# Optimization experiments

Hardware: AMD Instinct MI355X
Metric: run time of the kernel (lower is better)

The kernel has to match this reference:

```python
"""Hybrid bidirectional encoder block (1 layer): parallel gated token mixers + conv-gated MLP.

Input  x: (BATCH, SEQ, D_MODEL) float32.  Output: (BATCH, SEQ, D_MODEL).
Token-mixer sub-layer (sandwich RMSNorm):
  h = RMSNorm(x); z = h @ W_in  (one combined projection, columns split among
  attention q/k/v heads, short-conv u/B/C channels and the two branch gates)
  A: GQA, per-head RMS-normalised q/k, 2-D axial rotary (row = t // GRID_W,
     col = t % GRID_W), bidirectional, swept in 128-query blocks -> P_a -> D_MODEL
  B: short gated conv  B * dwconv3(C * u) -> P_b -> D_MODEL
  merge = sigmoid(g_a) * A + sigmoid(g_b) * B ; out = RMSNorm(merge @ W_out)
Channel-mixer sub-layer (sandwich RMSNorm): GLU MLP with centred depthwise
width-3 conv on the gate path before GELU.
"""
import jax, jax.numpy as jnp
from jax import lax
import numpy as np

D_MODEL = 1024
BATCH = 16
SEQ = 2048
DEPTH = 1

N_HEADS = 8
N_KV_HEADS = 2
HEAD_DIM = 128
Q_BLOCK = 128
GRID_W = 64
ROPE_THETA = 10000.0
AXIS_ROPE_DIM = HEAD_DIM // 2
D_CONV = D_MODEL
CONV_W = 3
D_FF = 2816
EPS = 1e-6
Q_W = N_HEADS * HEAD_DIM
KV_W = N_KV_HEADS * HEAD_DIM
IN_COLS = Q_W + 2 * KV_W + 3 * D_CONV + 2 * D_MODEL


def rmsnorm(x, g):
    xf = x.astype(jnp.float32)
    y = xf * lax.rsqrt(jnp.mean(xf * xf, axis=-1, keepdims=True) + EPS)
    return (y * g.astype(jnp.float32)).astype(x.dtype)


def dwconv3(x, w):
    xp = jnp.pad(x, ((0, 0), (1, 1), (0, 0)))
    return xp[:, :-2] * w[0] + xp[:, 1:-1] * w[1] + xp[:, 2:] * w[2]


def rope_tables(pos):
    half = AXIS_ROPE_DIM // 2
    freqs = ROPE_THETA ** (-jnp.arange(half, dtype=jnp.float32) / half)
    ang = pos[:, None] * freqs[None, :]
    ang = jnp.concatenate([ang, ang], axis=-1)
    return jnp.cos(ang), jnp.sin(ang)


def apply_rot(x, cos, sin):
    d = x.shape[-1] // 2
    rot = jnp.concatenate([-x[..., d:], x[..., :d]], axis=-1)
    c = cos[:, None, :].astype(x.dtype)
    s = sin[:, None, :].astype(x.dtype)
    return x * c + rot * s


def rope2d(x, tabs):
    cos_r, sin_r, cos_c, sin_c = tabs
    xr = apply_rot(x[..., :AXIS_ROPE_DIM], cos_r, sin_r)
    xc = apply_rot(x[..., AXIS_ROPE_DIM:], cos_c, sin_c)
    return jnp.concatenate([xr, xc], axis=-1)


def blocked_gqa(q, k, v):
    B, S = q.shape[0], q.shape[1]
    nblk = S // Q_BLOCK
    G = N_HEADS // N_KV_HEADS
    scale = HEAD_DIM ** -0.5
    qb = q.reshape(B, nblk, Q_BLOCK, N_KV_HEADS, G, HEAD_DIM).transpose(1, 0, 3, 4, 2, 5)
    kt = k.transpose(0, 2, 1, 3)
    vt = v.transpose(0, 2, 1, 3)

    def one_block(qblk):
        s = jnp.einsum('bkgqd,bksd->bkgqs', qblk, kt, preferred_element_type=jnp.float32) * scale
        p = jax.nn.softmax(s, axis=-1)
        return jnp.einsum('bkgqs,bksd->bkgqd', p.astype(vt.dtype), vt)

    o = lax.map(one_block, qb)
    return o.transpose(1, 0, 4, 2, 3, 5).reshape(B, S, N_HEADS * HEAD_DIM)


def mixer_sublayer(x, tabs, pre_g, w_in, gate_b, q_norm_g, k_norm_g, conv_w,
                   w_attn_proj, w_conv_proj, w_out, post_g):
    B, S, _ = x.shape
    h = rmsnorm(x, pre_g)
    z = h @ w_in
    splits = np.cumsum([Q_W, KV_W, KV_W, D_CONV, D_CONV, D_CONV, D_MODEL]).tolist()
    q, k, v, u, b_gate, c_gate, ga, gb = jnp.split(z, splits, axis=-1)
    q = rmsnorm(q.reshape(B, S, N_HEADS, HEAD_DIM), q_norm_g)
    k = rmsnorm(k.reshape(B, S, N_KV_HEADS, HEAD_DIM), k_norm_g)
    v = v.reshape(B, S, N_KV_HEADS, HEAD_DIM)
    q = rope2d(q, tabs)
    k = rope2d(k, tabs)
    y_a = blocked_gqa(q, k, v) @ w_attn_proj
    y_b = (b_gate * dwconv3(c_gate * u, conv_w)) @ w_conv_proj
    g_a = jax.nn.sigmoid(ga + gate_b[:D_MODEL])
    g_b = jax.nn.sigmoid(gb + gate_b[D_MODEL:])
    out = (g_a * y_a + g_b * y_b) @ w_out
    return rmsnorm(out, post_g)


def ffn_sublayer(x, pre_g, w_up, conv_w, w_down, post_g):
    h = rmsnorm(x, pre_g)
    up = h @ w_up
    a, b = jnp.split(up, 2, axis=-1)
    hidden = jax.nn.gelu(dwconv3(a, conv_w), approximate=True) * b
    return rmsnorm(hidden @ w_down, post_g)


def setup_inputs(seed: int = 0) -> dict:
    key = jax.random.key(seed)
    ks = jax.random.split(key, 16)
    nrm = lambda k, shape, s: jax.random.normal(k, shape, jnp.float32) * s
    gain = lambda k, n: 1.0 + nrm(k, (DEPTH, n), 0.02)
    return {
        "x": nrm(ks[0], (BATCH, SEQ, D_MODEL), 1.0),
        "mix_pre_g": gain(ks[1], D_MODEL),
        "w_in": nrm(ks[2], (DEPTH, D_MODEL, IN_COLS), D_MODEL ** -0.5),
        "gate_b": nrm(ks[3], (DEPTH, 2 * D_MODEL), 0.01),
        "q_norm_g": gain(ks[4], HEAD_DIM),
        "k_norm_g": gain(ks[5], HEAD_DIM),
        "mix_conv_w": nrm(ks[6], (DEPTH, CONV_W, D_CONV), CONV_W ** -0.5),
        "w_attn_proj": nrm(ks[7], (DEPTH, Q_W, D_MODEL), Q_W ** -0.5),
        "w_conv_proj": nrm(ks[8], (DEPTH, D_CONV, D_MODEL), D_CONV ** -0.5),
        "w_out": nrm(ks[9], (DEPTH, D_MODEL, D_MODEL), D_MODEL ** -0.5),
        "mix_post_g": gain(ks[10], D_MODEL),
        "ffn_pre_g": gain(ks[11], D_MODEL),
        "w_up": nrm(ks[12], (DEPTH, D_MODEL, 2 * D_FF), D_MODEL ** -0.5),
        "ffn_conv_w": nrm(ks[13], (DEPTH, CONV_W, D_FF), CONV_W ** -0.5),
        "w_down": nrm(ks[14], (DEPTH, D_FF, D_MODEL), D_FF ** -0.5),
        "ffn_post_g": gain(ks[15], D_MODEL),
    }


def reference(x, mix_pre_g, w_in, gate_b, q_norm_g, k_norm_g, mix_conv_w,
              w_attn_proj, w_conv_proj, w_out, mix_post_g, ffn_pre_g, w_up,
              ffn_conv_w, w_down, ffn_post_g):
    S = x.shape[1]
    ROWS = S // GRID_W
    rows, cols = jnp.meshgrid(jnp.arange(ROWS), jnp.arange(GRID_W), indexing='ij')
    row_pos = rows.reshape(-1).astype(jnp.float32)
    col_pos = cols.reshape(-1).astype(jnp.float32)
    cos_r, sin_r = rope_tables(row_pos)
    cos_c, sin_c = rope_tables(col_pos)
    tabs = (cos_r, sin_r, cos_c, sin_c)
    for l in range(DEPTH):
        x = x + mixer_sublayer(x, tabs, mix_pre_g[l], w_in[l], gate_b[l], q_norm_g[l],
                               k_norm_g[l], mix_conv_w[l], w_attn_proj[l], w_conv_proj[l],
                               w_out[l], mix_post_g[l])
        x = x + ffn_sublayer(x, ffn_pre_g[l], w_up[l], ffn_conv_w[l], w_down[l], ffn_post_g[l])
    return x
```

## Files before the change

### kernel.hip

```cpp
#include <hip/hip_runtime.h>
#include <hip/hip_cooperative_groups.h>
#include <cstdio>
#include <cstdint>
namespace cg = cooperative_groups;

constexpr int DM = 1024, NBATCH = 16, SEQ = 2048, MTOK = NBATCH * SEQ;
constexpr int NH = 8, NKV = 2, HD = 128, DFF = 2816, INC = 6656;
constexpr float RMS_EPS = 1e-6f;

namespace pg8 {
#define PG8_LAS __attribute__((address_space(3)))
typedef unsigned short bf16_t;
typedef short bf16x8 __attribute__((ext_vector_type(8)));
typedef float f32x4 __attribute__((ext_vector_type(4)));
typedef unsigned u32x4 __attribute__((ext_vector_type(4)));
constexpr int BM = 256, BK = 64, HALF = 128, HTB = HALF * BK * 2  , STAGE_BYTES = 8 * HTB, NXCD = 8, WGM = 8;

__host__ __device__ __forceinline__ int lds_byte(int r, int c) { const int st = (r >> 4) * 2 + (c >> 5), rr = r & 15, cc = c & 31, ob = rr * 64 + cc * 2; return st * 1024 + (ob ^ (((ob >> 9) & 1) << 5)); }
__host__ __device__ __forceinline__ void stage_rc(int b, int& R, int& C) { const int st = b / 1024, sb = b % 1024, swz = sb ^ (((sb >> 9) & 1) << 5); R = (st >> 1) * 16 + swz / 64; C = (st & 1) * 32 + (swz % 64) / 2; }
__host__ __device__ __forceinline__ int perm32(int rho) { const int n = rho >> 4, i = rho & 15; return 8 * (i >> 2) + 4 * n + (i & 3); }

struct Unit { int pm, pn; };
struct Gemm { const bf16_t* A; const bf16_t* Bt; int M, N, K; };

// ... 197 lines not shown
                for (int bj = 0; bj < 2; ++bj) { float b8[8]; unpack8(*(const u32x4*)(gb + off + bj * HALF), b8);
                    const f32x4 v0 = acc[ai][bj][m][0], v1 = acc[ai][bj][m][1];
                    u32x4 w; w.x = cvt_pk_bf16(v0[0] * b8[0], v0[1] * b8[1]); w.y = cvt_pk_bf16(v0[2] * b8[2], v0[3] * b8[3]); w.z = cvt_pk_bf16(v1[0] * b8[4], v1[1] * b8[5]); w.w = cvt_pk_bf16(v1[2] * b8[6], v1[3] * b8[7]);
                    *(u32x4*)(out + off + bj * HALF) = w; } }
    }
};
struct EpiF32 {
    static constexpr bool PERM = false, HAS_MID = false; static constexpr int MID_T = 0;
    float* out; int ldc;
    __device__ __forceinline__ void mid(f32x4 (&)[2][2][4][2], const Unit&, int, int, int, int) const {}
    __device__ __forceinline__ void operator()(f32x4 (&acc)[2][2][4][2], const Unit& u, int wr, int wc, int fr, int fq) const {
        const int row0 = u.pm * BM + wr * 64 + fr, col0 = u.pn * BM + wc * 32 + 4 * fq;
#pragma unroll
        for (int ai = 0; ai < 2; ++ai)
#pragma unroll
            for (int m = 0; m < 4; ++m) { float* rowp = out + (size_t)(row0 + ai * HALF + m * 16) * ldc + col0;
#pragma unroll
                for (int bj = 0; bj < 2; ++bj)
#pragma unroll
                    for (int n = 0; n < 2; ++n) *(f32x4*)(rowp + bj * HALF + n * 16) = acc[ai][bj][m][n]; }
    }
};
struct EpiBf {
    static constexpr bool PERM = true, HAS_MID = false; static constexpr int MID_T = 0;
    bf16_t* out; int ldc;
    __device__ __forceinline__ void mid(f32x4 (&)[2][2][4][2], const Unit&, int, int, int, int) const {}
    __device__ __forceinline__ void operator()(f32x4 (&acc)[2][2][4][2], const Unit& u, int wr, int wc, int fr, int fq) const {
        const int row0 = u.pm * BM + wr * 64 + fr, col0 = u.pn * BM + wc * 32 + 8 * fq;
#pragma unroll
        for (int ai = 0; ai < 2; ++ai)
#pragma unroll
            for (int m = 0; m < 4; ++m) { bf16_t* rowp = out + (size_t)(row0 + ai * HALF + m * 16) * ldc + col0;
#pragma unroll
                for (int bj = 0; bj < 2; ++bj) { const f32x4 v0 = acc[ai][bj][m][0], v1 = acc[ai][bj][m][1];
                    u32x4 w; w.x = cvt_pk_bf16(v0[0], v0[1]); w.y = cvt_pk_bf16(v0[2], v0[3]); w.z = cvt_pk_bf16(v1[0], v1[1]); w.w = cvt_pk_bf16(v1[2], v1[3]);
                    *(u32x4*)(rowp + bj * HALF) = w; } }
    }
};
struct EpiUp {
    static constexpr bool PERM = true, HAS_MID = false; static constexpr int MID_T = 0;
    bf16_t* upa; bf16_t* upb;
    __device__ __forceinline__ void mid(f32x4 (&)[2][2][4][2], const Unit&, int, int, int, int) const {}
    __device__ __forceinline__ void operator()(f32x4 (&acc)[2][2][4][2], const Unit& u, int wr, int wc, int fr, int fq) const {
        const int pn = u.pn; bf16_t* base = pn < 11 ? upa : upb; const int colt = (pn < 11 ? pn : pn - 11) * 256;
        const int row0 = u.pm * BM + wr * 64 + fr, col0 = colt + wc * 32 + 8 * fq;
#pragma unroll
        for (int ai = 0; ai < 2; ++ai)
#pragma unroll
            for (int m = 0; m < 4; ++m) { bf16_t* rowp = base + (size_t)(row0 + ai * HALF + m * 16) * DFF + col0;
#pragma unroll
                for (int bj = 0; bj < 2; ++bj) { const f32x4 v0 = acc[ai][bj][m][0], v1 = acc[ai][bj][m][1];
                    u32x4 w; w.x = cvt_pk_bf16(v0[0], v0[1]); w.y = cvt_pk_bf16(v0[2], v0[3]); w.z = cvt_pk_bf16(v1[0], v1[1]); w.w = cvt_pk_bf16(v1[2], v1[3]);
                    *(u32x4*)(rowp + bj * HALF) = w; } }
    }
};
}

namespace attn {
typedef unsigned short bf16;
constexpr int D = 128, NW = 8, QBLK = 32, KVBLK = 64;
constexpr float SCALE = 0.088388347648318440f;
constexpr float THR = 8.f;
constexpr int LDQ = 2048, LDK = 256, LDO = 2048;
constexpr size_t SHM_V = KVBLK * D * 2, SHM_K = KVBLK * D * 2, SHM_ATTN = 2 * SHM_V + 2 * SHM_K + NW * 64 * 4;
using bf16x8 = __attribute__((ext_vector_type(8))) short;
using s16x4  = __attribute__((ext_vector_type(4))) short;
using f32x16 = __attribute__((ext_vector_type(16))) float;
using f32x4  = __attribute__((ext_vector_type(4))) float;
using u32x4  = __attribute__((ext_vector_type(4))) unsigned;
#define KSWZ(row, colB) ((row) * 256 + ((colB) ^ (((row) & 7) << 4)))
#define SBAR() __builtin_amdgcn_sched_barrier(0)
__device__ __forceinline__ int crow(int r, int hi) { return (r & 3) + 8 * (r >> 2) + 4 * hi; }
__device__ __forceinline__ unsigned cvtpk(float lo, float hi) { unsigned r; asm volatile("v_cvt_pk_bf16_f32 %0, %1, %2" : "=v"(r) : "v"(lo), "v"(hi)); return r; }
__device__ __forceinline__ bf16x8 ld8(const bf16* p) { return *reinterpret_cast<const bf16x8*>(p); }

__device__ __forceinline__ void partialSM(f32x16& p0, f32x16& p1, float& m_reg, float& mn, float& alpha) {
  constexpr float C = SCALE * 1.4426950408889634f;
  float pmax = p0[0]; for (int r = 1; r < 16; ++r) pmax = fmaxf(pmax, p0[r]); for (int r = 0; r < 16; ++r) pmax = fmaxf(pmax, p1[r]);
  { auto rr = __builtin_amdgcn_permlane32_swap(__float_as_uint(pmax), __float_as_uint(pmax), false, false);
    pmax = fmaxf(__uint_as_float(rr[0]), __uint_as_float(rr[1])); }
  if (__builtin_expect(__all(pmax - m_reg <= THR / SCALE), 1)) { mn = m_reg; alpha = 1.f; }
  else { mn = fmaxf(m_reg, pmax); alpha = __builtin_amdgcn_exp2f((m_reg - mn) * C); m_reg = mn; }
  float mnC = -mn * C;
  for (int r = 0; r < 16; ++r) p0[r] = fmaf(p0[r], C, mnC); for (int r = 0; r < 16; ++r) p1[r] = fmaf(p1[r], C, mnC);
  for (int r = 0; r < 16; ++r) p0[r] = __builtin_amdgcn_exp2f(p0[r]);
}
__device__ __forceinline__ void finishSM(f32x16& p0, f32x16& p1, float alpha, float& l_reg, bf16x8& pa0, bf16x8& pa1, bf16x8& pa2, bf16x8& pa3) {
  for (int r = 0; r < 16; ++r) p1[r] = __builtin_amdgcn_exp2f(p1[r]);
  float ps = 0; for (int r = 0; r < 16; ++r) ps += p0[r]; for (int r = 0; r < 16; ++r) ps += p1[r];
  { auto rr = __builtin_amdgcn_permlane32_swap(__float_as_uint(ps), __float_as_uint(ps), false, false);
    ps = __uint_as_float(rr[0]) + __uint_as_float(rr[1]); }
  l_reg = l_reg * alpha + ps;
#define PK4(P, BASE, OUT) do { unsigned a0 = cvtpk(P[BASE + 0], P[BASE + 1]), a1 = cvtpk(P[BASE + 2], P[BASE + 3]);   \
    unsigned b0 = cvtpk(P[BASE + 4], P[BASE + 5]), b1 = cvtpk(P[BASE + 6], P[BASE + 7]);                              \
    auto r0 = __builtin_amdgcn_permlane32_swap(a0, b0, false, false); auto r1 = __builtin_amdgcn_permlane32_swap(a1, b1, false, false); \
    u32x4 w = {r0[0], r1[0], r0[1], r1[1]}; OUT = *reinterpret_cast<bf16x8*>(&w); } while (0)
  PK4(p0, 0, pa0); PK4(p0, 8, pa1); PK4(p1, 0, pa2); PK4(p1, 8, pa3);
#undef PK4
}
__device__ __forceinline__ void qkt(f32x16& p0, f32x16& p1, const bf16* Ks, const bf16x8* qr, int r32, int hi) {
  p0 = f32x16{}; p1 = f32x16{};
  for (int d0 = 0; d0 < 8; ++d0) { int cb = (d0 * 16 + hi * 8) * 2;
    bf16x8 b0 = *reinterpret_cast<const bf16x8*>((const char*)Ks + KSWZ(r32, cb));
    bf16x8 b1 = *reinterpret_cast<const bf16x8*>((const char*)Ks + KSWZ(32 + r32, cb));
    p0 = __builtin_amdgcn_mfma_f32_32x32x16_bf16(b0, qr[d0], p0, 0, 0, 0);
    p1 = __builtin_amdgcn_mfma_f32_32x32x16_bf16(b1, qr[d0], p1, 0, 0, 0); }
// ... 77 lines not shown
    __syncthreads(); SWAIT(); SWRITE(0, SE);
    RESC(alB); __syncthreads();
    SBAR(); qkt(pA0, pA1, K_lds, qr, r32, hi);
    finishSM(pB0, pB1, alB, l_reg, pa0, pa1, pa2, pa3); SBAR();
    if (j + 3 < NT) SLOAD(SE, (j + 3) * KVBLK); SBAR();
    pv_d0(o, vb0 + (int)SHM_V, pa0, pa1, pa2, pa3); partialSM(pA0, pA1, m_reg, mnA, alA);
    __syncthreads(); SWAIT(); SWRITE(1, SO);
    RESC(alA); __syncthreads();
  }
  SBAR(); qkt(pB0, pB1, (bf16*)((char*)K_lds + SHM_K), qr, r32, hi);
  finishSM(pA0, pA1, alA, l_reg, pa0, pa1, pa2, pa3); SBAR();
  pv_d0(o, vb0, pa0, pa1, pa2, pa3); partialSM(pB0, pB1, m_reg, mnB, alB);
  __syncthreads(); RESC(alB);
  finishSM(pB0, pB1, alB, l_reg, pa0, pa1, pa2, pa3); SBAR();
  pv_d0(o, vb0 + (int)SHM_V, pa0, pa1, pa2, pa3);
  if (hi == 0) li_l[r32] = l_reg; asm volatile("s_waitcnt lgkmcnt(0)" ::: "memory");
  float rli[16];
#pragma unroll
  for (int r = 0; r < 16; ++r) rli[r] = __builtin_amdgcn_rcpf(li_l[crow(r, hi)]);
  __syncthreads();
  { int sb = wid * 8192 + hi * 1024 + r32 * 2; asm volatile("" : "+v"(sb));
    char* stg = lds + sb;
#pragma unroll
    for (int r = 0; r < 16; ++r) {
#pragma unroll
      for (int d0 = 0; d0 < 4; ++d0) *(bf16*)(stg + ((r & 3) + 8 * (r >> 2)) * 256 + d0 * 64) = (bf16)(cvtpk(o[d0][r] * rli[r], 0.f) & 0xffffu); }
    asm volatile("s_waitcnt lgkmcnt(0)" ::: "memory");
    int rb = wid * 8192 + (lane >> 4) * 256 + (lane & 15) * 16; asm volatile("" : "+v"(rb));
    bf16* Ow = Ob + (long)(wid * QBLK + (lane >> 4)) * LDO + (lane & 15) * 8;
#pragma unroll
    for (int i = 0; i < 8; ++i) { const u32x4 v = *(const u32x4*)(lds + rb + i * 1024); *(u32x4*)(Ow + (long)(i * 4) * LDO) = v; } }
  __syncthreads();
#undef SLOAD
#undef SWRITE
#undef SWAIT
#undef RESC
}
#undef KSWZ
#undef SBAR
}

#define LAS __attribute__((address_space(3)))
typedef unsigned short bf16;
typedef unsigned v4u __attribute__((ext_vector_type(4)));
typedef float f32x4 __attribute__((ext_vector_type(4)));
constexpr size_t MiB = 1u << 20;
constexpr size_t WS_WIN = 0, WS_WCAT = 13 * MiB, WS_WOUT = 17 * MiB, WS_WUP = 19 * MiB, WS_WDOWN = 30 * MiB, WS_ROPE = 36 * MiB;
constexpr size_t WS_BAR = 36 * MiB + 65536;
constexpr size_t WS_XN = 40 * MiB;
constexpr size_t WS_ACAT = 104 * MiB;
constexpr size_t WS_K = 232 * MiB, WS_V = 248 * MiB;
constexpr size_t WS_U = 264 * MiB, WS_CG = 328 * MiB;
constexpr size_t WS_OUT = 264 * MiB;
constexpr size_t WS_UPA = 104 * MiB, WS_UPB = 280 * MiB;
constexpr size_t WS_DOWN = 104 * MiB;
constexpr size_t WS_END = 456 * MiB;
constexpr int LDS_BYTES = 131072 + 8192, LDS_CTL = 131072 + 4096;
constexpr int NPHASE = 11;

__device__ __forceinline__ unsigned pk2(float lo, float hi) { return pg8::cvt_pk_bf16(lo, hi); }
__device__ __forceinline__ float wave_sum(float v) {
#pragma unroll
    for (int o = 1; o < 64; o <<= 1) v += __shfl_xor(v, o);
    return v;
}
__device__ __forceinline__ void p0_transpose_item(const float* W, int N, bf16* WT, int ldwt, int koff, LAS float* scr, int item, int lane) {
    const int nblk = N / 64, kb = item / nblk, nb = item % nblk, k0 = 64 * kb, n0 = 64 * nb;
    f32x4 v[16];
#pragma unroll
    for (int i = 0; i < 16; ++i) v[i] = *(const f32x4*)(W + (size_t)(k0 + i * 4 + (lane >> 4)) * N + n0 + (lane & 15) * 4);
#pragma unroll
    for (int i = 0; i < 16; ++i) { LAS float* d = scr + (i * 4 + (lane >> 4)) * 65 + (lane & 15) * 4; d[0] = v[i].x; d[1] = v[i].y; d[2] = v[i].z; d[3] = v[i].w; }
    asm volatile("s_waitcnt lgkmcnt(0)" ::: "memory");
    const int c = lane & 7;
#pragma unroll
    for (int j = 0; j < 8; ++j) { const int n = (lane >> 3) + 8 * j; const LAS float* s = scr + (8 * c) * 65 + n;
        v4u o; o.x = pk2(s[0 * 65], s[1 * 65]); o.y = pk2(s[2 * 65], s[3 * 65]); o.z = pk2(s[4 * 65], s[5 * 65]); o.w = pk2(s[6 * 65], s[7 * 65]);
        *(v4u*)(WT + (size_t)(n0 + n) * ldwt + koff + k0 + 8 * c) = o; }
    asm volatile("s_waitcnt lgkmcnt(0)" ::: "memory");
}
__device__ __forceinline__ void ld8bf(const bf16* p, float (&f)[8]) { pg8::unpack8(*(const v4u*)p, f); }
__device__ __forceinline__ void st8bf(bf16* p, const float (&f)[8]) { *(v4u*)p = pg8::pack8(f); }
__device__ __forceinline__ f32x4 bf4(unsigned long long w) { const unsigned lo = (unsigned)w, hi = (unsigned)(w >> 32); return (f32x4){__uint_as_float(lo << 16), __uint_as_float(lo & 0xffff0000u), __uint_as_float(hi << 16), __uint_as_float(hi & 0xffff0000u)}; }
__device__ __forceinline__ float gelu_tanh(float v) {
    const float u = 0.7978845608028654f * (v + 0.044715f * v * v * v);
    return v * __builtin_amdgcn_rcpf(1.0f + __builtin_amdgcn_exp2f(-2.0f * 1.4426950408889634f * u));
}

#define GAS __attribute__((address_space(1)))
#define XB_TMO      128
#define XB_XCNT(j)  (256  + 64 * (j))
#define XB_XSUB(j)  (1280 + 64 * (j))
#define XB_XGEN(j)  (2304 + 64 * (j))
#define XB_TOP      3328
#define XB_TOPGEN   3392
#define XCD_BAR_WORDS 3456
#define XB_SPIN_CAP (1u << 18)

__device__ __forceinline__ unsigned xb_ld(unsigned* p)              { return __hip_atomic_load(p, __ATOMIC_RELAXED, __HIP_MEMORY_SCOPE_AGENT); }
__device__ __forceinline__ unsigned xb_add(unsigned* p, unsigned v) { return __hip_atomic_fetch_add(p, v, __ATOMIC_RELAXED, __HIP_MEMORY_SCOPE_AGENT); }
__device__ __forceinline__ unsigned xb_xcc_id() { return (unsigned)__builtin_amdgcn_s_getreg((3 << 11) | 20) & 0xFu; }
#define XB_SPIN(cond, bar) do { unsigned _sp = 0; while (cond) { __builtin_amdgcn_s_sleep(1); \
    if ((++_sp & 255u) == 0u) { if (xb_ld(&(bar)[XB_TMO])) break; if (_sp > XB_SPIN_CAP) { atomicAdd(&(bar)[XB_TMO], 1u); break; } } } } while (0)

struct XcdBarrier {
    unsigned* bar; unsigned x;
    volatile LAS unsigned* st;
};

__device__ __forceinline__ XcdBarrier xcd_barrier_post(unsigned* bar, volatile LAS unsigned* st) {
    XcdBarrier b; b.bar = bar; b.x = xb_xcc_id(); b.st = st;
    if (threadIdx.x == 0) (void)xb_add(&bar[XB_XCNT(b.x)], 1u);
    return b;
}
__device__ __forceinline__ void xcd_barrier_complete(unsigned* bar, unsigned x, unsigned& nloc, unsigned& nx) {
    const unsigned G = gridDim.x * gridDim.y * gridDim.z;
    unsigned sum, cnt, mine, sp = 0u;
    for (;;) {
        sum = 0u; cnt = 0u; mine = 0u;
#pragma unroll
        for (unsigned j = 0; j < 16; ++j) { const unsigned c = xb_ld(&bar[XB_XCNT(j)]); sum += c; cnt += (c > 0u) ? 1u : 0u; mine = (j == x) ? c : mine; }
        if (sum == G) break;
        __builtin_amdgcn_s_sleep(1);
        if ((++sp & 255u) == 0u) { if (xb_ld(&bar[XB_TMO])) break; if (sp > XB_SPIN_CAP) { atomicAdd(&bar[XB_TMO], 1u); break; } }
    }
    nloc = mine > 0u ? mine : 1u; nx = cnt > 0u ? cnt : 1u;
}

__device__ __forceinline__ void xcd_barrier(const XcdBarrier& b) {
    asm volatile("s_waitcnt vmcnt(0)" ::: "memory");
    __syncthreads();
    if (threadIdx.x == 0) {
        unsigned* bar = b.bar;
        __builtin_amdgcn_s_waitcnt(0);
        unsigned nloc = b.st[0], nx = b.st[1];
        if (nloc == 0u) { xcd_barrier_complete(bar, b.x, nloc, nx); b.st[0] = nloc; b.st[1] = nx; }
        const unsigned old = xb_add(&bar[XB_XSUB(b.x)], 1u);
        const unsigned gen = old / nloc;
        if (old + 1u == (gen + 1u) * nloc) {
            __builtin_amdgcn_fence(__ATOMIC_RELEASE, "agent");
            asm volatile("s_waitcnt vmcnt(0)" ::: "memory");
            const unsigned og = xb_add(&bar[XB_TOP], 1u);
            const unsigned tg = og / nx;
            if (og + 1u == (tg + 1u) * nx) xb_add(&bar[XB_TOPGEN], 1u);
            else XB_SPIN(xb_ld(&bar[XB_TOPGEN]) == tg, bar);
            __builtin_amdgcn_fence(__ATOMIC_ACQUIRE, "agent");
            xb_add(&bar[XB_XGEN(b.x)], 1u);
            asm volatile("s_waitcnt vmcnt(0)" ::: "memory");
        } else {
            XB_SPIN(xb_ld(&bar[XB_XGEN(b.x)]) == gen, bar);
            __builtin_amdgcn_fence(__ATOMIC_ACQUIRE, "agent");
            asm volatile("s_waitcnt vmcnt(0)" ::: "memory");
        }
    }
    __syncthreads();
}

struct Args { const float* in[16]; float* out; unsigned char* ws; int ph_lo, ph_hi; };

__global__ void __launch_bounds__(512, 2) mk_fwd(Args a) {
    extern __shared__ __attribute__((aligned(16))) unsigned char lds[];
    cg::grid_group grid = cg::this_grid();
    const int tid = threadIdx.x, lane = tid & 63, wave = __builtin_amdgcn_readfirstlane(tid >> 6);
    const int G = gridDim.x, bx = blockIdx.x;
    const int vcu = (G % 8 == 0) ? (bx % 8) * (G / 8) + bx / 8 : bx;
    const int gw = vcu * 8 + wave, NGW = G * 8;
    const int gtid = vcu * 512 + tid, NGT = G * 512;
    unsigned char* ws = a.ws;
    const float* x = a.in[0]; const float* mix_pre_g = a.in[1]; const float* w_in = a.in[2]; const float* gate_b = a.in[3];
    const float* q_norm_g = a.in[4]; const float* k_norm_g = a.in[5]; const float* mix_conv_w = a.in[6]; const float* w_attn_proj = a.in[7];
    const float* w_conv_proj = a.in[8]; const float* w_out = a.in[9]; const float* mix_post_g = a.in[10]; const float* ffn_pre_g = a.in[11];
    const float* w_up = a.in[12]; const float* ffn_conv_w = a.in[13]; const float* w_down = a.in[14]; const float* ffn_post_g = a.in[15];
    float* out = a.out;
    bf16* WinT = (bf16*)(ws + WS_WIN); bf16* WcatT = (bf16*)(ws + WS_WCAT); bf16* WoutT = (bf16*)(ws + WS_WOUT); bf16* WupT = (bf16*)(ws + WS_WUP); bf16* WdownT = (bf16*)(ws + WS_WDOWN);
    float* rope = (float*)(ws + WS_ROPE);
    bf16* XN = (bf16*)(ws + WS_XN); bf16* ACAT = (bf16*)(ws + WS_ACAT); bf16* KB = (bf16*)(ws + WS_K); bf16* VB = (bf16*)(ws + WS_V);
    bf16* UB = (bf16*)(ws + WS_U); bf16* CGB = (bf16*)(ws + WS_CG); bf16* GA = (bf16*)out; bf16* GB = (bf16*)out + (size_t)MTOK * DM;
    bf16* OUTB = (bf16*)(ws + WS_OUT); bf16* UPA = (bf16*)(ws + WS_UPA); bf16* UPB = (bf16*)(ws + WS_UPB); bf16* DOWNB = (bf16*)(ws + WS_DOWN);
    const int lo = a.ph_lo, hi = a.ph_hi;
#ifndef PHMASK
#define PHMASK 0x7ff
#endif
#define IN(k) (((PHMASK >> (k)) & 1) && lo <= (k) && (k) < hi)
#define SEAM(k) do { xcd_barrier(bar); } while (0)
    LAS unsigned char* ldsl = (LAS unsigned char*)lds;
    if (tid < 64) ((LAS unsigned*)(ldsl + LDS_CTL))[tid] = 0u;
    __syncthreads();
    unsigned* barw = (unsigned*)(ws + WS_BAR);
    const XcdBarrier bar = xcd_barrier_post(barw, (volatile LAS unsigned*)(ldsl + LDS_CTL + 32));
    if (a.ph_hi < 0) grid.sync();

    if (IN(0)) {
        LAS float* scr = (LAS float*)(ldsl + wave * 16640);
        constexpr int I_IN = 16 * (INC / 64), I_SQ = 16 * 16, I_UP = 16 * (2 * DFF / 64), I_DN = (DFF / 64) * 16;
        constexpr int NITEMS = I_IN + 3 * I_SQ + I_UP + I_DN;
        for (int it = gw; it < NITEMS; it += NGW) {
            int r = it;
            if (r < I_IN) { p0_transpose_item(w_in, INC, WinT, 1024, 0, scr, r, lane); continue; } r -= I_IN;
            if (r < I_SQ) { p0_transpose_item(w_attn_proj, DM, WcatT, 2048, 0, scr, r, lane); continue; } r -= I_SQ;
            if (r < I_SQ) { p0_transpose_item(w_conv_proj, DM, WcatT, 2048, 1024, scr, r, lane); continue; } r -= I_SQ;
            if (r < I_SQ) { p0_transpose_item(w_out, DM, WoutT, 1024, 0, scr, r, lane); continue; } r -= I_SQ;
            if (r < I_UP) { p0_transpose_item(w_up, 2 * DFF, WupT, 1024, 0, scr, r, lane); continue; } r -= I_UP;
            p0_transpose_item(w_down, DM, WdownT, DFF, 0, scr, r, lane);
        }
        for (int e = gtid; e < 64 * 32; e += NGT) { const int pos = e >> 5, f = e & 31;
            const float freq = __builtin_amdgcn_exp2f(-(float)f * (13.287712379549449f / 32.0f));
            const float rev = (float)pos * freq * 0.15915494309189535f;
            rope[2 * e] = __builtin_amdgcn_cosf(rev); rope[2 * e + 1] = __builtin_amdgcn_sinf(rev); }
        f32x4 g[4];
#pragma unroll
        for (int j = 0; j < 4; ++j) g[j] = ((const f32x4*)mix_pre_g)[lane + 64 * j];
        for (int m = gw; m < MTOK; m += 2 * NGW) {
            const int m2 = m + NGW; const bool has2 = m2 < MTOK;
            const f32x4* xr = (const f32x4*)(x + (size_t)m * DM) + lane; const f32x4* xr2 = (const f32x4*)(x + (size_t)(has2 ? m2 : m) * DM) + lane; f32x4 v[4], u[4]; float s = 0.f, s2 = 0.f;
#pragma unroll
            for (int j = 0; j < 4; ++j) { v[j] = xr[64 * j]; u[j] = xr2[64 * j]; }
#pragma unroll
            for (int j = 0; j < 4; ++j) { s += (v[j].x * v[j].x + v[j].y * v[j].y) + (v[j].z * v[j].z + v[j].w * v[j].w); s2 += (u[j].x * u[j].x + u[j].y * u[j].y) + (u[j].z * u[j].z + u[j].w * u[j].w); }
            const float rs = 1.0f / sqrtf(wave_sum(s) * (1.0f / DM) + RMS_EPS), rs2 = 1.0f / sqrtf(wave_sum(s2) * (1.0f / DM) + RMS_EPS);
            unsigned long long* o8 = (unsigned long long*)(XN + (size_t)m * DM) + lane;
#pragma unroll
            for (int j = 0; j < 4; ++j) { const f32x4 y = v[j] * rs * g[j]; o8[64 * j] = (unsigned long long)pk2(y.x, y.y) | ((unsigned long long)pk2(y.z, y.w) << 32); }
            if (has2) { unsigned long long* p8 = (unsigned long long*)(XN + (size_t)m2 * DM) + lane;
#pragma unroll
                for (int j = 0; j < 4; ++j) { const f32x4 y = u[j] * rs2 * g[j]; p8[64 * j] = (unsigned long long)pk2(y.x, y.y) | ((unsigned long long)pk2(y.z, y.w) << 32); } }
        }
    }
    SEAM(0);
    if (IN(1)) {
        pg8::Gemm g{XN, WinT, MTOK, INC, DM}; pg8::StaticOrder S; S.init(MTOK, INC, G, bx);
        pg8::EpiIn E{ACAT, KB, VB, UB, CGB, GA, GB, gate_b};
        pg8::gemm_phase<pg8::EpiIn, pg8::StaticOrder, true, true>(ldsl, g, S, E);
    }
    SEAM(1);
    if (IN(2)) {
        { const int l32 = lane & 31, l16 = lane & 15; float kg[8];
#pragma unroll
          for (int j = 0; j < 8; ++j) kg[j] = k_norm_g[l16 * 8 + j];
          for (int it = gw; it < MTOK / 2; it += NGW) { const int row = it * 2 + (lane >> 5), t = row & (SEQ - 1);
            bf16* kp = KB + (size_t)row * 256 + l32 * 8; float v[8]; ld8bf(kp, v);
            const int pos = (l16 & 8) ? (t & 63) : (t >> 6); const float* tp = rope + ((size_t)pos * 32 + (l16 & 3) * 8) * 2;
            f32x4 cs[4];
#pragma unroll
            for (int q = 0; q < 4; ++q) cs[q] = *(const f32x4*)(tp + 4 * q);
            float ss = 0.f;
#pragma unroll
            for (int j = 0; j < 8; ++j) ss += v[j] * v[j];
            ss += __shfl_xor(ss, 1); ss += __shfl_xor(ss, 2); ss += __shfl_xor(ss, 4); ss += __shfl_xor(ss, 8);
            const float rs = 1.0f / sqrtf(ss * (1.0f / 128.0f) + RMS_EPS); const float sg = (l16 & 4) ? 1.0f : -1.0f; float o8[8];
#pragma unroll
            for (int j = 0; j < 8; ++j) { v[j] *= rs * kg[j]; const float p = __shfl_xor(v[j], 4); const float c = cs[j >> 1][2 * (j & 1)], s = cs[j >> 1][2 * (j & 1) + 1]; o8[j] = v[j] * c + sg * p * s; }
            st8bf(kp, o8); } }
        for (int it = gtid; it < (MTOK / 32) * 128; it += NGT) { const int cc = it & 127, rc = it >> 7, c0 = cc * 8, r0 = rc * 32;
            float w0[8], w1[8], w2[8];
#pragma unroll
            for (int j = 0; j < 8; ++j) { w0[j] = mix_conv_w[c0 + j]; w1[j] = mix_conv_w[DM + c0 + j]; w2[j] = mix_conv_w[2 * DM + c0 + j]; }
// ... 15 lines not shown
                else { ld8bf(UB + (size_t)(row + 1) * DM + c0, t1); ld8bf(CGB + (size_t)(row + 1) * DM + c0, t2);
#pragma unroll
                    for (int j = 0; j < 8; ++j) nxt[j] = t1[j] * t2[j]; }
                float bg[8], o8[8]; bf16* bp = ACAT + (size_t)row * 2048 + 1024 + c0; ld8bf(bp, bg);
#pragma unroll
                for (int j = 0; j < 8; ++j) { o8[j] = bg[j] * (w0[j] * prev[j] + w1[j] * cur[j] + w2[j] * nxt[j]); prev[j] = cur[j]; cur[j] = nxt[j]; }
                st8bf(bp, o8); }
        }
    }
    SEAM(2);
    if (IN(3)) {
        int seq_rt = SEQ; asm volatile("" : "+s"(seq_rt));
        for (int i = 0;; ++i) { const int L = i * G + bx; if (L >= NBATCH * NH * (SEQ / 256)) break;
            int grp, s; if (G == 256) { grp = i * 8 + (bx & 7); s = bx >> 3; } else { grp = L >> 5; s = L & 31; }
            const int b = grp >> 1, kvh = grp & 1, h = kvh * 4 + (s >> 3), qb = s & 7;
            const size_t row0 = (size_t)b * SEQ + qb * 256;
            attn::attn_unit(ACAT + row0 * 2048 + h * 128, KB + (size_t)b * SEQ * 256 + kvh * 128, VB + (size_t)b * SEQ * 256 + kvh * 128,
                            ACAT + row0 * 2048 + h * 128, qb * 256, q_norm_g, rope, seq_rt, (char*)lds); }
    }
    SEAM(3);
    if (IN(4)) {
        pg8::Gemm g{ACAT, WcatT, MTOK, DM, 2048}; pg8::StaticOrder S; S.init(MTOK, DM, G, bx);
        pg8::EpiMerge E{GA, GB, XN};
        pg8::gemm_phase<pg8::EpiMerge, pg8::StaticOrder, true, true>(ldsl, g, S, E);
    }
    SEAM(4);
    if (IN(5)) {
        pg8::Gemm g{XN, WoutT, MTOK, DM, DM}; pg8::StaticOrder S; S.init(MTOK, DM, G, bx);
        pg8::EpiBf E{OUTB, DM};
        pg8::gemm_phase<pg8::EpiBf, pg8::StaticOrder, true, true>(ldsl, g, S, E);
    }
    SEAM(5);
    if (IN(6)) {
        f32x4 g1[4], g2[4];
#pragma unroll
        for (int j = 0; j < 4; ++j) { g1[j] = ((const f32x4*)mix_post_g)[lane + 64 * j]; g2[j] = ((const f32x4*)ffn_pre_g)[lane + 64 * j]; }
        for (int m = gw; m < MTOK; m += NGW) {
            const unsigned long long* orow = (const unsigned long long*)(OUTB + (size_t)m * DM) + lane; const f32x4* xr = (const f32x4*)(x + (size_t)m * DM) + lane; f32x4 v[4], xv[4]; float s = 0.f;
#pragma unroll
            for (int j = 0; j < 4; ++j) { v[j] = bf4(orow[64 * j]); xv[j] = xr[64 * j]; s += (v[j].x * v[j].x + v[j].y * v[j].y) + (v[j].z * v[j].z + v[j].w * v[j].w); }
            const float rs = 1.0f / sqrtf(wave_sum(s) * (1.0f / DM) + RMS_EPS); float s2 = 0.f;
            f32x4* o4 = (f32x4*)(out + (size_t)m * DM) + lane;
#pragma unroll
            for (int j = 0; j < 4; ++j) { v[j] = xv[j] + v[j] * rs * g1[j]; o4[64 * j] = v[j]; s2 += (v[j].x * v[j].x + v[j].y * v[j].y) + (v[j].z * v[j].z + v[j].w * v[j].w); }
            const float rs2 = 1.0f / sqrtf(wave_sum(s2) * (1.0f / DM) + RMS_EPS);
            unsigned long long* o8 = (unsigned long long*)(XN + (size_t)m * DM) + lane;
#pragma unroll
            for (int j = 0; j < 4; ++j) { const f32x4 y = v[j] * rs2 * g2[j]; o8[64 * j] = (unsigned long long)pk2(y.x, y.y) | ((unsigned long long)pk2(y.z, y.w) << 32); }
        }
    }
    SEAM(6);
    if (IN(7)) {
        pg8::Gemm g{XN, WupT, MTOK, 2 * DFF, DM}; pg8::StaticOrder S; S.init(MTOK, 2 * DFF, G, bx);
        pg8::EpiUp E{UPA, UPB};
        pg8::gemm_phase<pg8::EpiUp, pg8::StaticOrder, true, true>(ldsl, g, S, E);
    }
    SEAM(7);
    if (IN(8)) {
        constexpr int NCC = DFF / 8;
        for (int it = gtid; it < (MTOK / 32) * NCC; it += NGT) { const int cc = it % NCC, rc = it / NCC, c0 = cc * 8, r0 = rc * 32;
            float w0[8], w1[8], w2[8];
#pragma unroll
            for (int j = 0; j < 8; ++j) { w0[j] = ffn_conv_w[c0 + j]; w1[j] = ffn_conv_w[DFF + c0 + j]; w2[j] = ffn_conv_w[2 * DFF + c0 + j]; }
            float prev[8], cur[8], nxt[8];
            if ((r0 & (SEQ - 1)) == 0) {
#pragma unroll
                for (int j = 0; j < 8; ++j) prev[j] = 0.f; }
            else ld8bf(UPA + (size_t)(r0 - 1) * DFF + c0, prev);
            ld8bf(UPA + (size_t)r0 * DFF + c0, cur);
#pragma unroll 4
            for (int r = 0; r < 32; ++r) { const int row = r0 + r;
                if (((row + 1) & (SEQ - 1)) == 0) {
#pragma unroll
                    for (int j = 0; j < 8; ++j) nxt[j] = 0.f; }
                else ld8bf(UPA + (size_t)(row + 1) * DFF + c0, nxt);
                float bg[8], o8[8]; bf16* bp = UPB + (size_t)row * DFF + c0; ld8bf(bp, bg);
#pragma unroll
                for (int j = 0; j < 8; ++j) { o8[j] = gelu_tanh(w0[j] * prev[j] + w1[j] * cur[j] + w2[j] * nxt[j]) * bg[j]; prev[j] = cur[j]; cur[j] = nxt[j]; }
                st8bf(bp, o8); }
        }
    }
    SEAM(8);
    if (IN(9)) {
        pg8::Gemm g{UPB, WdownT, MTOK, DM, DFF}; pg8::StaticOrder S; S.init(MTOK, DM, G, bx);
        pg8::EpiBf E{DOWNB, DM};
        pg8::gemm_phase<pg8::EpiBf, pg8::StaticOrder, true, true>(ldsl, g, S, E);
    }
    SEAM(9);
    if (IN(10)) {
        f32x4 g1[4];
#pragma unroll
        for (int j = 0; j < 4; ++j) g1[j] = ((const f32x4*)ffn_post_g)[lane + 64 * j];
        for (int m = gw; m < MTOK; m += NGW) {
            const unsigned long long* drow = (const unsigned long long*)(DOWNB + (size_t)m * DM) + lane; f32x4* o4 = (f32x4*)(out + (size_t)m * DM) + lane; f32x4 v[4], xv[4]; float s = 0.f;
#pragma unroll
            for (int j = 0; j < 4; ++j) { v[j] = bf4(drow[64 * j]); xv[j] = o4[64 * j]; s += (v[j].x * v[j].x + v[j].y * v[j].y) + (v[j].z * v[j].z + v[j].w * v[j].w); }
            const float rs = 1.0f / sqrtf(wave_sum(s) * (1.0f / DM) + RMS_EPS);
#pragma unroll
            for (int j = 0; j < 4; ++j) o4[64 * j] = xv[j] + v[j] * rs * g1[j];
        }
    }
#undef IN
#undef SEAM
}

extern "C" void kernel_launch(void* const* d_in, const int* in_sizes, int n_in, void* d_out, int out_size, void* d_ws, size_t ws_size, hipStream_t stream) {
    static int grid = 0;
    if (grid == 0) {
        if (n_in != 16 || in_sizes[0] != MTOK * DM || out_size != MTOK * DM || ws_size < WS_END) {
            fprintf(stderr, "kernel_launch: unexpected shapes: n_in %d in0 %d out %d ws %zu (need >= %zu)\n", n_in, n_in > 0 ? in_sizes[0] : -1, out_size, ws_size, (size_t)WS_END); grid = -1; return; }
        int dev = 0, cus = 0, per_cu = 0;
        if (hipGetDevice(&dev) != hipSuccess || hipDeviceGetAttribute(&cus, hipDeviceAttributeMultiprocessorCount, dev) != hipSuccess) { grid = -1; return; }
        if (hipFuncSetAttribute((const void*)mk_fwd, hipFuncAttributeMaxDynamicSharedMemorySize, LDS_BYTES) != hipSuccess) { fprintf(stderr, "kernel_launch: hipFuncSetAttribute failed\n"); grid = -1; return; }
        if (hipOccupancyMaxActiveBlocksPerMultiprocessor(&per_cu, (const void*)mk_fwd, 512, LDS_BYTES) != hipSuccess || per_cu < 1) { fprintf(stderr, "kernel_launch: occupancy query gave %d\n", per_cu); per_cu = 1; }
        (void)hipGetLastError();
        grid = cus * per_cu;
        fprintf(stderr, "kernel_launch: grid %d (cus %d x %d)\n", grid, cus, per_cu);
    }
    if (grid < 0) return;
    if (hipMemsetAsync((char*)d_ws + WS_BAR, 0, XCD_BAR_WORDS * 4, stream) != hipSuccess) { fprintf(stderr, "kernel_launch: memset failed\n"); return; }
    Args a{};
    for (int i = 0; i < 16; ++i) a.in[i] = (const float*)d_in[i];
    a.out = (float*)d_out; a.ws = (unsigned char*)d_ws; a.ph_lo = 0; a.ph_hi = NPHASE;
    void* args[] = {&a};
    const hipError_t e = hipLaunchCooperativeKernel((const void*)mk_fwd, dim3(grid), dim3(512), args, LDS_BYTES, stream);
    if (e != hipSuccess) fprintf(stderr, "kernel_launch: cooperative launch failed: %s (grid %d)\n", hipGetErrorString(e), grid);
}
```

Baseline: 1.787 ms.

## Fuse FFN gate conv and GELU-gating into up-projection GEMM epilogue

The up-projection weight columns are interleaved at transpose time, so each GEMM tile holds matching gate and value channels. The epilogue then computes the width-3 depthwise conv across rows with DPP lane moves, applies GELU times the value, and writes only the gated hidden bf16 tensor. Values at the tile row edges are saved to small fp32 side buffers, and a light fix-up phase recomputes the first and last row of each 64-row block using the neighbouring block. This removes the separate full-size UPA write and the conv pass that re-read both halves. In exchange the epilogue carries more register pressure and arithmetic, and correctness depends on the DPP row-shift semantics and the edge bookkeeping.

```diff
diff --git a/kernel.hip b/kernel.hip
--- a/kernel.hip
+++ b/kernel.hip
@@ -273,6 +273,45 @@
                 for (int bj = 0; bj < 2; ++bj) { const f32x4 v0 = acc[ai][bj][m][0], v1 = acc[ai][bj][m][1];
                     u32x4 w; w.x = cvt_pk_bf16(v0[0], v0[1]); w.y = cvt_pk_bf16(v0[2], v0[3]); w.z = cvt_pk_bf16(v1[0], v1[1]); w.w = cvt_pk_bf16(v1[2], v1[3]);
                     *(u32x4*)(rowp + bj * HALF) = w; } }
+    }
+};
+template <int CTRL> __device__ __forceinline__ float dpp_mv(float old, float src) { return __builtin_bit_cast(float, __builtin_amdgcn_update_dpp(__builtin_bit_cast(int, old), __builtin_bit_cast(int, src), CTRL, 0xf, 0xf, false)); }
+__device__ __forceinline__ float gelu_tanh_(float v) {
+    const float u = v * (0.7978845608028654f + 0.035677408136300125f * v * v);
+    return v * __builtin_amdgcn_rcpf(1.0f + __builtin_amdgcn_exp2f(-2.885390081777927f * u));
+}
+struct EpiUpFused {
+    static constexpr bool PERM = true, HAS_MID = false; static constexpr int MID_T = 0;
+    bf16_t* hid; const float* cw; float* eP; float* eA; float* eB;
+    __device__ __forceinline__ void mid(f32x4 (&)[2][2][4][2], const Unit&, int, int, int, int) const {}
+    __device__ __forceinline__ void operator()(f32x4 (&acc)[2][2][4][2], const Unit& u, int wr, int wc, int fr, int fq) const {
+        const int ch0 = u.pn * 128 + wc * 32 + 8 * fq;
+        f32x4 w0[2], w1[2], w2[2];
+#pragma unroll
+        for (int n = 0; n < 2; ++n) { w0[n] = *(const f32x4*)(cw + ch0 + 4 * n); w1[n] = *(const f32x4*)(cw + DFF + ch0 + 4 * n); w2[n] = *(const f32x4*)(cw + 2 * DFF + ch0 + 4 * n); }
+#pragma unroll
+        for (int ai = 0; ai < 2; ++ai) { const int rowb = u.pm * BM + ai * HALF + wr * 64, blk = rowb >> 6;
+#pragma unroll
+            for (int m = 0; m < 4; ++m) { f32x4 hv[2], cvv[2];
+#pragma unroll
+                for (int n = 0; n < 2; ++n) { const f32x4 a = acc[ai][0][m][n], b = acc[ai][1][m][n]; f32x4 pv, nx;
+#pragma unroll
+                    for (int e = 0; e < 4; ++e) {
+                        float up = 0.f, dn = 0.f;
+                        if (m > 0) up = dpp_mv<0x121>(0.f, acc[ai][0][m > 0 ? m - 1 : 0][n][e]);
+                        if (m < 3) dn = dpp_mv<0x12F>(0.f, acc[ai][0][m < 3 ? m + 1 : 3][n][e]);
+                        pv[e] = dpp_mv<0x111>(up, a[e]);
+                        nx[e] = dpp_mv<0x101>(dn, a[e]);
+                    }
+                    const f32x4 cv = w0[n] * pv + w1[n] * a + w2[n] * nx; cvv[n] = cv;
+#pragma unroll
+                    for (int e = 0; e < 4; ++e) hv[n][e] = gelu_tanh_(cv[e]) * b[e]; }
+                u32x4 w; w.x = cvt_pk_bf16(hv[0][0], hv[0][1]); w.y = cvt_pk_bf16(hv[0][2], hv[0][3]); w.z = cvt_pk_bf16(hv[1][0], hv[1][1]); w.w = cvt_pk_bf16(hv[1][2], hv[1][3]);
+                *(u32x4*)(hid + (size_t)(rowb + m * 16 + fr) * DFF + ch0) = w;
+                if ((m == 0 && fr == 0) || (m == 3 && fr == 15)) { const size_t eo = (size_t)(blk * 2 + (m == 3 ? 1 : 0)) * DFF + ch0;
+#pragma unroll
+                    for (int n = 0; n < 2; ++n) { *(f32x4*)(eP + eo + 4 * n) = cvv[n]; *(f32x4*)(eA + eo + 4 * n) = acc[ai][0][m][n]; *(f32x4*)(eB + eo + 4 * n) = acc[ai][1][m][n]; } }
+            } }
     }
 };
 }
@@ -456,7 +495,7 @@
 constexpr size_t WS_K = 232 * MiB, WS_V = 248 * MiB;
 constexpr size_t WS_U = 264 * MiB, WS_CG = 328 * MiB;
 constexpr size_t WS_OUT = 264 * MiB;
-constexpr size_t WS_UPA = 104 * MiB, WS_UPB = 280 * MiB;
+constexpr size_t WS_EDGE = 104 * MiB, WS_UPB = 280 * MiB;
 constexpr size_t WS_DOWN = 104 * MiB;
 constexpr size_t WS_END = 456 * MiB;
 constexpr int LDS_BYTES = 131072 + 8192, LDS_CTL = 131072 + 4096;
@@ -468,8 +507,9 @@
     for (int o = 1; o < 64; o <<= 1) v += __shfl_xor(v, o);
     return v;
 }
-__device__ __forceinline__ void p0_transpose_item(const float* W, int N, bf16* WT, int ldwt, int koff, LAS float* scr, int item, int lane) {
+template <int UPMAP> __device__ __forceinline__ void p0_transpose_item(const float* W, int N, bf16* WT, int ldwt, int koff, LAS float* scr, int item, int lane) {
     const int nblk = N / 64, kb = item / nblk, nb = item % nblk, k0 = 64 * kb, n0 = 64 * nb;
+    const int r0 = UPMAP ? ((n0 < DFF) ? 256 * (n0 / 128) + (n0 % 128) : 256 * ((n0 - DFF) / 128) + 128 + ((n0 - DFF) % 128)) : n0;
     f32x4 v[16];
 #pragma unroll
     for (int i = 0; i < 16; ++i) v[i] = *(const f32x4*)(W + (size_t)(k0 + i * 4 + (lane >> 4)) * N + n0 + (lane & 15) * 4);
@@ -480,7 +520,7 @@
 #pragma unroll
     for (int j = 0; j < 8; ++j) { const int n = (lane >> 3) + 8 * j; const LAS float* s = scr + (8 * c) * 65 + n;
         v4u o; o.x = pk2(s[0 * 65], s[1 * 65]); o.y = pk2(s[2 * 65], s[3 * 65]); o.z = pk2(s[4 * 65], s[5 * 65]); o.w = pk2(s[6 * 65], s[7 * 65]);
-        *(v4u*)(WT + (size_t)(n0 + n) * ldwt + koff + k0 + 8 * c) = o; }
+        *(v4u*)(WT + (size_t)(r0 + n) * ldwt + koff + k0 + 8 * c) = o; }
     asm volatile("s_waitcnt lgkmcnt(0)" ::: "memory");
 }
 __device__ __forceinline__ void ld8bf(const bf16* p, float (&f)[8]) { pg8::unpack8(*(const v4u*)p, f); }
@@ -580,7 +620,7 @@
     float* rope = (float*)(ws + WS_ROPE);
     bf16* XN = (bf16*)(ws + WS_XN); bf16* ACAT = (bf16*)(ws + WS_ACAT); bf16* KB = (bf16*)(ws + WS_K); bf16* VB = (bf16*)(ws + WS_V);
     bf16* UB = (bf16*)(ws + WS_U); bf16* CGB = (bf16*)(ws + WS_CG); bf16* GA = (bf16*)out; bf16* GB = (bf16*)out + (size_t)MTOK * DM;
-    bf16* OUTB = (bf16*)(ws + WS_OUT); bf16* UPA = (bf16*)(ws + WS_UPA); bf16* UPB = (bf16*)(ws + WS_UPB); bf16* DOWNB = (bf16*)(ws + WS_DOWN);
+    bf16* OUTB = (bf16*)(ws + WS_OUT); float* EDGP = (float*)(ws + WS_EDGE); float* EDGA = EDGP + (size_t)(MTOK / 64) * 2 * DFF; float* EDGB = EDGA + (size_t)(MTOK / 64) * 2 * DFF; bf16* UPB = (bf16*)(ws + WS_UPB); bf16* DOWNB = (bf16*)(ws + WS_DOWN);
     const int lo = a.ph_lo, hi = a.ph_hi;
 #ifndef PHMASK
 #define PHMASK 0x7ff
@@ -600,12 +640,12 @@
         constexpr int NITEMS = I_IN + 3 * I_SQ + I_UP + I_DN;
         for (int it = gw; it < NITEMS; it += NGW) {
             int r = it;
-            if (r < I_IN) { p0_transpose_item(w_in, INC, WinT, 1024, 0, scr, r, lane); continue; } r -= I_IN;
-            if (r < I_SQ) { p0_transpose_item(w_attn_proj, DM, WcatT, 2048, 0, scr, r, lane); continue; } r -= I_SQ;
-            if (r < I_SQ) { p0_transpose_item(w_conv_proj, DM, WcatT, 2048, 1024, scr, r, lane); continue; } r -= I_SQ;
-            if (r < I_SQ) { p0_transpose_item(w_out, DM, WoutT, 1024, 0, scr, r, lane); continue; } r -= I_SQ;
-            if (r < I_UP) { p0_transpose_item(w_up, 2 * DFF, WupT, 1024, 0, scr, r, lane); continue; } r -= I_UP;
-            p0_transpose_item(w_down, DM, WdownT, DFF, 0, scr, r, lane);
+            if (r < I_IN) { p0_transpose_item<0>(w_in, INC, WinT, 1024, 0, scr, r, lane); continue; } r -= I_IN;
+            if (r < I_SQ) { p0_transpose_item<0>(w_attn_proj, DM, WcatT, 2048, 0, scr, r, lane); continue; } r -= I_SQ;
+            if (r < I_SQ) { p0_transpose_item<0>(w_conv_proj, DM, WcatT, 2048, 1024, scr, r, lane); continue; } r -= I_SQ;
+            if (r < I_SQ) { p0_transpose_item<0>(w_out, DM, WoutT, 1024, 0, scr, r, lane); continue; } r -= I_SQ;
+            if (r < I_UP) { p0_transpose_item<1>(w_up, 2 * DFF, WupT, 1024, 0, scr, r, lane); continue; } r -= I_UP;
+            p0_transpose_item<0>(w_down, DM, WdownT, DFF, 0, scr, r, lane);
         }
         for (int e = gtid; e < 64 * 32; e += NGT) { const int pos = e >> 5, f = e & 31;
             const float freq = __builtin_amdgcn_exp2f(-(float)f * (13.287712379549449f / 32.0f));
@@ -727,32 +767,18 @@
     SEAM(6);
     if (IN(7)) {
         pg8::Gemm g{XN, WupT, MTOK, 2 * DFF, DM}; pg8::StaticOrder S; S.init(MTOK, 2 * DFF, G, bx);
-        pg8::EpiUp E{UPA, UPB};
-        pg8::gemm_phase<pg8::EpiUp, pg8::StaticOrder, true, true>(ldsl, g, S, E);
+        pg8::EpiUpFused E{UPB, ffn_conv_w, EDGP, EDGA, EDGB};
+        pg8::gemm_phase<pg8::EpiUpFused, pg8::StaticOrder, true, true>(ldsl, g, S, E);
     }
     SEAM(7);
     if (IN(8)) {
-        constexpr int NCC = DFF / 8;
-        for (int it = gtid; it < (MTOK / 32) * NCC; it += NGT) { const int cc = it % NCC, rc = it / NCC, c0 = cc * 8, r0 = rc * 32;
-            float w0[8], w1[8], w2[8];
-#pragma unroll
-            for (int j = 0; j < 8; ++j) { w0[j] = ffn_conv_w[c0 + j]; w1[j] = ffn_conv_w[DFF + c0 + j]; w2[j] = ffn_conv_w[2 * DFF + c0 + j]; }
-            float prev[8], cur[8], nxt[8];
-            if ((r0 & (SEQ - 1)) == 0) {
-#pragma unroll
-                for (int j = 0; j < 8; ++j) prev[j] = 0.f; }
-            else ld8bf(UPA + (size_t)(r0 - 1) * DFF + c0, prev);
-            ld8bf(UPA + (size_t)r0 * DFF + c0, cur);
-#pragma unroll 4
-            for (int r = 0; r < 32; ++r) { const int row = r0 + r;
-                if (((row + 1) & (SEQ - 1)) == 0) {
-#pragma unroll
-                    for (int j = 0; j < 8; ++j) nxt[j] = 0.f; }
-                else ld8bf(UPA + (size_t)(row + 1) * DFF + c0, nxt);
-                float bg[8], o8[8]; bf16* bp = UPB + (size_t)row * DFF + c0; ld8bf(bp, bg);
-#pragma unroll
-                for (int j = 0; j < 8; ++j) { o8[j] = gelu_tanh(w0[j] * prev[j] + w1[j] * cur[j] + w2[j] * nxt[j]) * bg[j]; prev[j] = cur[j]; cur[j] = nxt[j]; }
-                st8bf(bp, o8); }
+        constexpr int NC4 = DFF / 4;
+        for (int it = gtid; it < (MTOK / 64) * 2 * NC4; it += NGT) { const int c4 = it % NC4, bt = it / NC4, tb = bt & 1, blk = bt >> 1, ch = c4 * 4;
+            const size_t eo = (size_t)bt * DFF + ch; f32x4 cv = *(const f32x4*)(EDGP + eo); const f32x4 b = *(const f32x4*)(EDGB + eo);
+            const int t = blk * 64 + (tb ? 63 : 0);
+            if (tb == 0) { if ((t & (SEQ - 1)) != 0) cv += *(const f32x4*)(ffn_conv_w + ch) * *(const f32x4*)(EDGA + (size_t)(bt - 1) * DFF + ch); }
+            else { if (((t + 1) & (SEQ - 1)) != 0) cv += *(const f32x4*)(ffn_conv_w + 2 * DFF + ch) * *(const f32x4*)(EDGA + (size_t)(bt + 1) * DFF + ch); }
+            *(unsigned long long*)(UPB + (size_t)t * DFF + ch) = (unsigned long long)pk2(pg8::gelu_tanh_(cv.x) * b.x, pg8::gelu_tanh_(cv.y) * b.y) | ((unsigned long long)pk2(pg8::gelu_tanh_(cv.z) * b.z, pg8::gelu_tanh_(cv.w) * b.w) << 32);
         }
     }
     SEAM(8);
```

Result: faster. 1.700 ms (-4.8%).
